# Optimization experiments

Hardware: AMD Instinct MI355X
Metric: run time of the kernel (lower is better)

## Reference

```python
"""Hybrid decoder trunk: DEPTH layers, each = RMSNorm -> four parallel causal token mixers
(short gated conv, chunked causal spatial-gating MLP, multi-scale trailing-pool mixer,
forgetting attention) fed from ONE combined input projection, each branch lifted to D_MODEL,
merged by per-channel sigmoid gates, ONE output projection, residual add; then
RMSNorm -> PEER product-key single-neuron expert FFN, residual add. Final RMSNorm.
Input x: (BATCH, SEQ, D_MODEL) float32. Output: (BATCH, SEQ, D_MODEL).
"""
import jax, jax.numpy as jnp
from jax import lax

D_MODEL = 2048
BATCH = 1
SEQ = 8192
DEPTH = 4

HEAD_DIM = 128
GROUPS = 4
BRANCH_W = GROUPS * HEAD_DIM
N_BRANCH = 4
CONV_W = 3
CHUNK = 128
POOL_WINDOWS = (2, 4, 8, 16)
Q_BLOCK = 128
PEER_HEADS = 8
PEER_KEYS = 128
PEER_N = PEER_KEYS * PEER_KEYS
PEER_DKEY = 256
PEER_HALF = PEER_DKEY // 2
PEER_TOPK = 16
TOKEN_BLOCK = 128
EPS = 1e-6

OFF_A = 0
OFF_B = OFF_A + 3 * BRANCH_W
OFF_C = OFF_B + 2 * BRANCH_W
OFF_D = OFF_C + BRANCH_W
OFF_G = OFF_D + 3 * BRANCH_W + GROUPS


def rmsnorm(x, g):
    xf = x.astype(jnp.float32)
    y = xf * lax.rsqrt(jnp.mean(xf * xf, axis=-1, keepdims=True) + EPS)
    return (y * g.astype(jnp.float32)).astype(x.dtype)


def short_conv_mixer(cols, conv_w):
    b, c, h = jnp.split(cols, 3, axis=-1)
    z = c * h
    kern = conv_w[:, None, :].astype(z.dtype)
    y = lax.conv_general_dilated(z, kern, window_strides=(1,), padding=((CONV_W - 1, 0),),
                                 dimension_numbers=('NWC', 'WIO', 'NWC'),
                                 feature_group_count=BRANCH_W)
    return b * y


def sgu_mixer(cols, norm_g, w_s, bias):
    zc = jax.nn.gelu(cols)
    u, v = jnp.split(zc, 2, axis=-1)
    v = rmsnorm(v, norm_g)
    bsz, s, _ = v.shape
    v = v.reshape(bsz, s // CHUNK, CHUNK, GROUPS, HEAD_DIM)
    mask = jnp.tril(jnp.ones((CHUNK, CHUNK), dtype=bool))
    w = jnp.where(mask[None], w_s, 0).astype(v.dtype)
    sv = jnp.einsum('gts,bcsgd->bctgd', w, v) + bias.T[:, :, None].astype(v.dtype)
    return u * sv.reshape(bsz, s, BRANCH_W)


def pool_mixer(p, pool_w, scale):
    bsz, s, _ = p.shape
    pf = p.astype(jnp.float32)
    cs = jnp.concatenate([jnp.zeros((bsz, 1, BRANCH_W), jnp.float32), jnp.cumsum(pf, axis=1)], axis=1)
    t = jnp.arange(1, s + 1, dtype=jnp.float32)
    outs = []
    for g, w in enumerate(POOL_WINDOWS):
        sl = slice(g * HEAD_DIM, (g + 1) * HEAD_DIM)
        csg = cs[..., sl]
        lag = jnp.concatenate([jnp.zeros((bsz, w - 1, HEAD_DIM), jnp.float32), csg[:, :s - w + 1]], axis=1)
        mean = (csg[:, 1:] - lag) / jnp.minimum(t, float(w))[None, :, None]
        outs.append(mean - pf[..., sl])
    pooled = jnp.stack(outs, axis=2).astype(p.dtype)
    y = jnp.einsum('bsgi,gio->bsgo', pooled, pool_w)
    return y.reshape(bsz, s, BRANCH_W) * scale


def forgetting_attention(cols, forget_b):
    bsz, s, _ = cols.shape
    q = cols[..., 0:BRANCH_W].reshape(bsz, s, GROUPS, HEAD_DIM)
    k = cols[..., BRANCH_W:2 * BRANCH_W].reshape(bsz, s, GROUPS, HEAD_DIM)
    v = cols[..., 2 * BRANCH_W:3 * BRANCH_W].reshape(bsz, s, GROUPS, HEAD_DIM)
    f_logit = cols[..., 3 * BRANCH_W:].astype(jnp.float32) + forget_b.astype(jnp.float32)
    F = jnp.cumsum(jax.nn.log_sigmoid(f_logit), axis=1)
    Fk = jnp.transpose(F, (0, 2, 1))
    nblk = s // Q_BLOCK
    qb = q.reshape(bsz, nblk, Q_BLOCK, GROUPS, HEAD_DIM).transpose(1, 0, 2, 3, 4)
    Fb = F.reshape(bsz, nblk, Q_BLOCK, GROUPS).transpose(1, 0, 3, 2)
    key_pos = jnp.arange(s)
    scale = HEAD_DIM ** -0.5

    def block(args):
        q_i, F_i, i = args
        qpos = i * Q_BLOCK + jnp.arange(Q_BLOCK)
        sc = jnp.einsum('bqhd,bkhd->bhqk', q_i, k).astype(jnp.float32) * scale
        sc = sc + F_i[..., None] - Fk[:, :, None, :]
        sc = jnp.where((qpos[:, None] >= key_pos[None, :])[None, None], sc, -jnp.inf)
        pr = jax.nn.softmax(sc, axis=-1).astype(v.dtype)
        return jnp.einsum('bhqk,bkhd->bqhd', pr, v)

    o = lax.map(block, (qb, Fb, jnp.arange(nblk)))
    return o.transpose(1, 0, 2, 3, 4).reshape(bsz, s, BRANCH_W)


def peer_ffn(h, wq, keys, u_tab, v_tab):
    bsz, s, d = h.shape
    q = (h @ wq).reshape(bsz, s, PEER_HEADS, 2, PEER_HALF)
    sc = jnp.einsum('bshpc,hpnc->bshpn', q, keys).astype(jnp.float32)
    vals, idx = lax.top_k(sc, PEER_TOPK)
    cand = vals[..., 0, :, None] + vals[..., 1, None, :]
    cand_idx = idx[..., 0, :, None] * PEER_KEYS + idx[..., 1, None, :]
    kk = PEER_TOPK * PEER_TOPK
    top_vals, top_pos = lax.top_k(cand.reshape(bsz, s, PEER_HEADS, kk), PEER_TOPK)
    expert = jnp.take_along_axis(cand_idx.reshape(bsz, s, PEER_HEADS, kk), top_pos, axis=-1)
    gate = jax.nn.softmax(top_vals, axis=-1).astype(h.dtype)
    nblk = (bsz * s) // TOKEN_BLOCK
    hb = h.reshape(nblk, TOKEN_BLOCK, d)
    eb = expert.reshape(nblk, TOKEN_BLOCK, PEER_HEADS, PEER_TOPK)
    gb = gate.reshape(nblk, TOKEN_BLOCK, PEER_HEADS, PEER_TOPK)

    def block(args):
        h_i, e_i, g_i = args
        u = u_tab[e_i]
        a = g_i * jax.nn.gelu(jnp.einsum('td,thkd->thk', h_i, u))
        return jnp.einsum('thk,thkd->td', a, v_tab[e_i])

    out = lax.map(block, (hb, eb, gb))
    return out.reshape(bsz, s, d)


def setup_inputs(seed: int = 0) -> dict:
    key = jax.random.key(seed)
    ks = jax.random.split(key, 24)
    f32 = jnp.float32
    nrm = lambda k, shape, sc: jax.random.normal(k, shape, f32) * sc
    D = D_MODEL
    x = nrm(ks[0], (BATCH, SEQ, D), 1.0)
    norm1_g = 1.0 + nrm(ks[1], (DEPTH, D), 0.05)
    w_mix = nrm(ks[2], (DEPTH, D, OFF_D + 3 * BRANCH_W), D ** -0.5)
    w_fg = nrm(ks[3], (DEPTH, D, GROUPS), 0.1 * D ** -0.5)
    w_gate = nrm(ks[4], (DEPTH, D, N_BRANCH * D), D ** -0.5)
    w_in = jnp.concatenate([w_mix, w_fg, w_gate], axis=-1)
    conv_w = nrm(ks[5], (DEPTH, CONV_W, BRANCH_W), CONV_W ** -0.5)
    sgu_norm_g = 1.0 + nrm(ks[6], (DEPTH, BRANCH_W), 0.05)
    sgu_w = nrm(ks[7], (DEPTH, GROUPS, CHUNK, CHUNK), CHUNK ** -0.5)
    sgu_b = 1.0 + nrm(ks[8], (DEPTH, GROUPS, CHUNK), 0.1)
    pool_w = nrm(ks[9], (DEPTH, GROUPS, HEAD_DIM, HEAD_DIM), HEAD_DIM ** -0.5)
    pool_scale = 1.0 + nrm(ks[10], (DEPTH, BRANCH_W), 0.1)
    forget_b = 2.0 + nrm(ks[11], (DEPTH, GROUPS), 0.5)
    w_branch = nrm(ks[12], (DEPTH, N_BRANCH, BRANCH_W, D), BRANCH_W ** -0.5)
    w_out = nrm(ks[13], (DEPTH, D, D), D ** -0.5)
    norm2_g = 1.0 + nrm(ks[14], (DEPTH, D), 0.05)
    peer_wq = nrm(ks[15], (DEPTH, D, PEER_HEADS * PEER_DKEY), D ** -0.5)
    peer_keys = nrm(ks[16], (DEPTH, PEER_HEADS, 2, PEER_KEYS, PEER_HALF), PEER_HALF ** -0.5)
    peer_u = nrm(ks[17], (DEPTH, PEER_N, D), D ** -0.5)
    peer_v = nrm(ks[18], (DEPTH, PEER_N, D), (PEER_HEADS * PEER_TOPK) ** -0.5)
    final_g = 1.0 + nrm(ks[19], (D,), 0.05)
    return {"x": x, "norm1_g": norm1_g, "w_in": w_in, "conv_w": conv_w,
            "sgu_norm_g": sgu_norm_g, "sgu_w": sgu_w, "sgu_b": sgu_b,
            "pool_w": pool_w, "pool_scale": pool_scale, "forget_b": forget_b,
            "w_branch": w_branch, "w_out": w_out, "norm2_g": norm2_g,
            "peer_wq": peer_wq, "peer_keys": peer_keys, "peer_u": peer_u,
            "peer_v": peer_v, "final_g": final_g}


def reference(x, norm1_g, w_in, conv_w, sgu_norm_g, sgu_w, sgu_b, pool_w, pool_scale,
              forget_b, w_branch, w_out, norm2_g, peer_wq, peer_keys, peer_u, peer_v, final_g):
    bsz, s, d = x.shape
    h = x
    for l in range(DEPTH):
        xn = rmsnorm(h, norm1_g[l])
        z = xn @ w_in[l]
        oa = short_conv_mixer(z[..., OFF_A:OFF_B], conv_w[l])
        ob = sgu_mixer(z[..., OFF_B:OFF_C], sgu_norm_g[l], sgu_w[l], sgu_b[l])
        oc = pool_mixer(z[..., OFF_C:OFF_D], pool_w[l], pool_scale[l])
        od = forgetting_attention(z[..., OFF_D:OFF_G], forget_b[l])
        branches = jnp.stack([oa, ob, oc, od], axis=2)
        gates = jax.nn.sigmoid(z[..., OFF_G:].reshape(bsz, s, N_BRANCH, d))
        y = jnp.einsum('bsnm,nmd->bsnd', branches, w_branch[l])
        merged = jnp.einsum('bsnd,bsnd->bsd', gates, y)
        h = h + merged @ w_out[l]
        h = h + peer_ffn(rmsnorm(h, norm2_g[l]), peer_wq[l], peer_keys[l], peer_u[l], peer_v[l])
    return rmsnorm(h, final_g)
```

## Files before the change

### kernel.hip

```cpp
#include <hip/hip_runtime.h>
#include <cstdio>
#include <cstdint>

#define LAS __attribute__((address_space(3)))
#define GAS __attribute__((address_space(1)))
typedef unsigned short bf16_t;
typedef short bf16x8 __attribute__((ext_vector_type(8)));
typedef short s16x4 __attribute__((ext_vector_type(4)));
typedef float f32x2 __attribute__((ext_vector_type(2)));
typedef float f32x4 __attribute__((ext_vector_type(4)));
typedef float f32x16 __attribute__((ext_vector_type(16)));
typedef unsigned u32x2 __attribute__((ext_vector_type(2)));
typedef unsigned u32x4 __attribute__((ext_vector_type(4)));
typedef long i64x2 __attribute__((ext_vector_type(2)));

#ifndef N_LAUNCH_MODE
#define N_LAUNCH_MODE 1
#endif

constexpr int SEQ = 8192, DM = 2048, DEPTH = 4, BWID = 512;
constexpr int NMIX = 4608, NGATE = 8192, NIN = 12800, INCOLS = 12804;
constexpr int PEER_N = 16384;
constexpr float A_SCALE = 64.f;
constexpr float V_SCALE = 16.f;
// ... 872 lines not shown
#pragma unroll
            for (int i = 0; i < 16; ++i) L[i] = cand[i];
            sort16_desc(L);
#pragma unroll
            for (int ch = 1; ch < 4; ++ch) { float C[16];
#pragma unroll
                for (int i = 0; i < 16; ++i) C[i] = cand[ch * 16 + i];
                sort16_desc(C); merge16_desc(L, C); }
        }
        float val[16]; int ex[16]; float mx = -__builtin_inff();
#pragma unroll
        for (int i = 0; i < 16; ++i) { const unsigned ab = __float_as_uint(L[i]) & 255u; const unsigned ua = __float_as_uint(A[ab >> 4]), ub = __float_as_uint(B[ab & 15]);
            val[i] = __uint_as_float(ua & ~127u) + __uint_as_float(ub & ~127u); ex[i] = (int)((ua & 127u) * 128u + (ub & 127u)); mx = fmaxf(mx, val[i]); }
        float sum = 0.f;
#pragma unroll
        for (int i = 0; i < 16; ++i) { val[i] = __expf(val[i] - mx); sum += val[i]; }
        const float inv = 1.f / sum;
        int* pi = p.pidx + (size_t)(t0 + tid) * 128 + hd * 16; float* pg = p.pgate + (size_t)(t0 + tid) * 128 + hd * 16;
#pragma unroll
        for (int i = 0; i < 16; ++i) { pi[i] = ex[i]; pg[i] = val[i] * inv; }
    }
}
__device__ __forceinline__ void vm_wait_le(int n) {
    if (n >= 19) asm volatile("s_waitcnt vmcnt(19)" ::: "memory");
    else if (n >= 16) asm volatile("s_waitcnt vmcnt(16)" ::: "memory");
    else if (n >= 15) asm volatile("s_waitcnt vmcnt(15)" ::: "memory");
    else if (n >= 12) asm volatile("s_waitcnt vmcnt(12)" ::: "memory");
    else if (n >= 8) asm volatile("s_waitcnt vmcnt(8)" ::: "memory");
    else if (n >= 4) asm volatile("s_waitcnt vmcnt(4)" ::: "memory");
    else asm volatile("s_waitcnt vmcnt(0)" ::: "memory");
}
__device__ __forceinline__ bool claim_item(unsigned* cnt, unsigned nchunk, volatile LAS unsigned* misc, int tid, int& q, int& chunk) {
    __syncthreads();
    if (tid < 64) {
        const unsigned x2 = (xb_xcc_id() & 7u) * 2u; unsigned res = 0xffffffffu;
        unsigned k = misc[1];
        for (int tries = 0; tries < 32; ++tries) {
            const unsigned qx = (x2 + k) & 15u;
            unsigned c = 0u;
            if (tid == 0) c = __hip_atomic_fetch_add(cnt + 64 * qx, 1u, __ATOMIC_RELAXED, __HIP_MEMORY_SCOPE_AGENT);
            c = __builtin_amdgcn_readfirstlane(c);
            if (c < nchunk) { res = (qx << 16) | c; break; }
            unsigned hv = 0xffffffffu;
            if (tid < 16) hv = __hip_atomic_load(cnt + 64 * ((x2 + (unsigned)tid) & 15u), __ATOMIC_RELAXED, __HIP_MEMORY_SCOPE_AGENT);
            const unsigned long long open = __ballot(hv < nchunk) & 0xffffull;
            if (open == 0ull) break;
            k = (unsigned)__builtin_ctzll(open);
        }
        if (tid == 0) { misc[0] = res; misc[1] = k; }
    }
    __syncthreads();
    const unsigned r = misc[0];
    if (r == 0xffffffffu) return false;
    q = (int)(r >> 16); chunk = (int)(r & 0xffffu); return true;
}
__device__ __forceinline__ void gather1_phase(const Params& p, int l, LAS unsigned char* lds, int rep = 0) {
    const int tid = ltid(), wid = __builtin_amdgcn_readfirstlane(tid >> 6), lane = tid & 63, r = lane & 15, c = lane >> 4;
    volatile LAS unsigned* misc = (volatile LAS unsigned*)(lds + LDS_MISC);
    unsigned* cnt = p.ctl + CW_QCNT + ((l * 2 + 0) * 2 + rep) * 16 * 64;
    if (tid == 0) misc[1] = 0u;
    LAS unsigned char* buf = lds + wid * 16384;
    LAS unsigned char* sm = lds + 131072 + wid * 2304;
    const int rowi = lane >> 3, j = lane & 7, fw = rowi >> 1, frd = (r >> 1) & 7;
    const int bk0 = (int)(uintptr_t)buf + r * 128 + ((c ^ frd) * 16), bk1 = (int)(uintptr_t)buf + r * 128 + (((4 + c) ^ frd) * 16);
    float mk[8];
#pragma unroll
    for (int g = 0; g < 8; ++g) mk[g] = ((r >> 1) == g) ? 1.f : 0.f;
    const bool odd = (r & 1) != 0;
    int q, chunk;
    const int cpos = (lbid() >> 3) % 5; bool cpend = (l + 1 < DEPTH) && rep == 0;
    bool dry = false;
    for (int ndone = 0;; ++ndone) {
        if (cpend && (dry || ndone == cpos)) { pro::conv_share(p, l + 1, 0, lds); cpend = false; }
        if (dry) break;
        if (!claim_item(cnt, (unsigned)(SEQ / (8 * TPW)), misc, tid, q, chunk)) { dry = true; if (!cpend) break; continue; }

        const int tw = chunk * (8 * TPW) + wid * TPW;
        float acc[TPW][2];
#pragma unroll
        for (int i = 0; i < TPW; ++i) { acc[i][0] = 0.f; acc[i][1] = 0.f; }
#define G1_DMAQ(Q, EN) do { _Pragma("unroll") for (int nn = 0; nn < 4; ++nn) { const int n = ((Q) & 1) * 4 + nn; const int e = (EN)[(Q) * 4 + nn]; \
                        const unsigned char* src = ub + (unsigned)((unsigned)e * 128u + (unsigned)((j ^ ((n & 1) * 4 + fw)) * 16)); \
                        __builtin_amdgcn_global_load_lds((const unsigned*)src, (LAS unsigned*)(buf + ((Q) >> 1) * 8192 + n * 1024), 16, 0, 0); } } while (0)
#define G1_CQ(Q, H0, H1, I, NEXT, EN) do { const int gga = ((Q) & 1) * 2, ga = ((Q) >> 1) * 4 + gga;     \
                        i64x2 A0a = *(const LAS i64x2*)(uintptr_t)(bk0 + ((Q) >> 1) * 8192 + gga * 2048), A1a = *(const LAS i64x2*)(uintptr_t)(bk1 + ((Q) >> 1) * 8192 + gga * 2048); \
                        i64x2 A0b = *(const LAS i64x2*)(uintptr_t)(bk0 + ((Q) >> 1) * 8192 + gga * 2048 + 2048), A1b = *(const LAS i64x2*)(uintptr_t)(bk1 + ((Q) >> 1) * 8192 + gga * 2048 + 2048); \
                        asm volatile("s_waitcnt lgkmcnt(0)" : "+v"(A0a), "+v"(A1a), "+v"(A0b), "+v"(A1b) :: "memory");     \
                        if (NEXT) G1_DMAQ(Q, EN); \
                        f32x4 Ca = __builtin_amdgcn_mfma_f32_16x16x32_fp8_fp8(A0a[0], (H0)[0], (f32x4){0.f, 0.f, 0.f, 0.f}, 0, 0, 0); \
                        f32x4 Cb = __builtin_amdgcn_mfma_f32_16x16x32_fp8_fp8(A0b[0], (H0)[0], (f32x4){0.f, 0.f, 0.f, 0.f}, 0, 0, 0); \
                        Ca = __builtin_amdgcn_mfma_f32_16x16x32_fp8_fp8(A0a[1], (H0)[1], Ca, 0, 0, 0); Cb = __builtin_amdgcn_mfma_f32_16x16x32_fp8_fp8(A0b[1], (H0)[1], Cb, 0, 0, 0); \
                        Ca = __builtin_amdgcn_mfma_f32_16x16x32_fp8_fp8(A1a[0], (H1)[0], Ca, 0, 0, 0); Cb = __builtin_amdgcn_mfma_f32_16x16x32_fp8_fp8(A1b[0], (H1)[0], Cb, 0, 0, 0); \
                        Ca = __builtin_amdgcn_mfma_f32_16x16x32_fp8_fp8(A1a[1], (H1)[1], Ca, 0, 0, 0); Cb = __builtin_amdgcn_mfma_f32_16x16x32_fp8_fp8(A1b[1], (H1)[1], Cb, 0, 0, 0); \
                        acc[I][0] = fmaf(mk[ga], odd ? Ca[2] : Ca[0], acc[I][0]); acc[I][1] = fmaf(mk[ga], odd ? Ca[3] : Ca[1], acc[I][1]); \
                        acc[I][0] = fmaf(mk[ga + 1], odd ? Cb[2] : Cb[0], acc[I][0]); acc[I][1] = fmaf(mk[ga + 1], odd ? Cb[3] : Cb[1], acc[I][1]); } while (0)
#define G1_SMALLD(SLOT, TI) do { const int* ip_ = p.pidx + (size_t)(tw + (TI)) * 128 + lane; \
                        __builtin_amdgcn_global_load_lds((const unsigned*)ip_, (LAS unsigned*)(sm + (SLOT) * 768), 4, 0, 0); \
                        __builtin_amdgcn_global_load_lds((const unsigned*)(ip_ + 64), (LAS unsigned*)(sm + (SLOT) * 768 + 256), 4, 0, 0); \
                        __builtin_amdgcn_global_load_lds((const unsigned*)(hs0 + (size_t)(TI) * DM), (LAS unsigned*)(sm + (SLOT) * 768 + 512), 4, 0, 0); } while (0)
#define G1_RDIX(SLOT, EN) do { _Pragma("unroll") for (int m = 0; m < 16; ++m) (EN)[m] = *(const LAS int*)(sm + (SLOT) * 768 + (m * 8 + rowi) * 4); } while (0)
#define G1_RDHY(SLOT, H0, H1) do { H0 = *(const LAS i64x2*)(sm + (SLOT) * 768 + 512 + c * 16); H1 = *(const LAS i64x2*)(sm + (SLOT) * 768 + 512 + 64 + c * 16); } while (0)
        {
            const int s = q;
            const unsigned char* ub = p.uS8 + ((size_t)(l * 16 + s) * PEER_N) * 128;
            const unsigned char* hs0 = p.hn8 + (size_t)tw * DM + s * 128 + (lane & 31) * 4;
            int en[16]; i64x2 hyc0, hyc1;
            G1_SMALLD(0, 0); G1_SMALLD(1, 1);
            asm volatile("s_waitcnt vmcnt(0)" ::: "memory"); __builtin_amdgcn_sched_barrier(0);
            G1_RDIX(0, en);
            G1_DMAQ(0, en); G1_DMAQ(1, en); G1_DMAQ(2, en); G1_DMAQ(3, en);
            __builtin_amdgcn_sched_barrier(0);
#pragma unroll
            for (int i = 0; i < TPW; ++i) {
#pragma unroll
                for (int qq = 0; qq < 4; ++qq) {
                    const int nyoung = 4 * ((3 - qq) + ((i + 1 < TPW) ? qq : 0)) + ((qq > 0 && i + 2 < TPW) ? 3 : 0);
                    vm_wait_le(nyoung); __builtin_amdgcn_sched_barrier(0);
                    if (qq == 0) {
                        G1_RDHY(i % 3, hyc0, hyc1);
                        if (i + 1 < TPW) G1_RDIX((i + 1) % 3, en);
                        if (i + 2 < TPW) G1_SMALLD((i + 2) % 3, i + 2);
                        __builtin_amdgcn_sched_barrier(0); }
                    G1_CQ(qq, hyc0, hyc1, i, (i + 1 < TPW), en);
                    __builtin_amdgcn_sched_barrier(0);
                }
            }
        }
#undef G1_SMALLD
#undef G1_RDIX
#undef G1_RDHY
#undef G1_DMAQ
#undef G1_CQ
        const int j0 = 16 * (r >> 1) + 4 * c + 2 * (r & 1);
#pragma unroll
        for (int i = 0; i < TPW; ++i) *(unsigned*)((bf16_t*)p.pq + ((size_t)q * SEQ + tw + i) * 128 + j0) = cvtpk(acc[i][0], acc[i][1]);
    }
}
__device__ __forceinline__ void gather_reduce_phase(const Params& p, const float* rs2, size_t gtid, size_t ngt) {
    for (size_t i = gtid; i < (size_t)SEQ * 128 / 4; i += ngt) {
        f32x4 sum = (f32x4){0.f, 0.f, 0.f, 0.f};
#pragma unroll
        for (int q = 0; q < 16; ++q) { const u32x2 w = ((const u32x2*)((const bf16_t*)p.pq + (size_t)q * SEQ * 128))[i]; sum[0] += bflo(w.x); sum[1] += bfhi(w.x); sum[2] += bflo(w.y); sum[3] += bfhi(w.y); }
        sum *= (1.0f / U_SCALE) * rs2[i >> 5];
        const f32x4 g = ((const f32x4*)p.pgate)[i];
        int w = __builtin_amdgcn_cvt_pk_fp8_f32(clamp8(A_SCALE * g[0] * gelu_t(sum[0])), clamp8(A_SCALE * g[1] * gelu_t(sum[1])), 0, false);
        w = __builtin_amdgcn_cvt_pk_fp8_f32(clamp8(A_SCALE * g[2] * gelu_t(sum[2])), clamp8(A_SCALE * g[3] * gelu_t(sum[3])), w, true);
        ((unsigned*)p.aB8)[i] = (unsigned)w;
    }
}
__device__ __forceinline__ void gather2_phase(const Params& p, int l, LAS unsigned char* lds, int rep = 0) {
    bf16_t* podst = p.po + (rep ? (size_t)SEQ * DM : (size_t)0);
    const int tid = ltid(), wid = __builtin_amdgcn_readfirstlane(tid >> 6), lane = tid & 63, r = lane & 15, c = lane >> 4;
    volatile LAS unsigned* misc = (volatile LAS unsigned*)(lds + LDS_MISC);
    unsigned* cnt = p.ctl + CW_QCNT + ((l * 2 + 1) * 2 + rep) * 16 * 64;
    if (tid == 0) misc[1] = 0u;
    LAS unsigned char* buf = lds + wid * 16384;
    LAS unsigned char* sm = lds + 131072 + wid * 2304;
    const int rowi = lane >> 3, j = lane & 7;
    const int gsw_w = ((rowi >> 1) & 1);
    const int q4 = (lane & 15) >> 2, pl = lane & 3, gl = (q4 >> 1) | ((c & 1) << 1);
    int bnb[4];
#pragma unroll
    for (int nb = 0; nb < 4; ++nb) bnb[nb] = (int)(uintptr_t)buf + (c * 8 + q4) * 128 + pl * 8 + 32 * (nb ^ gl);
    int q, chunk;
    const int cpos = (lbid() >> 3) % 5; bool cpend = (l + 1 < DEPTH) && rep == 0;
    bool dry = false;
    for (int ndone = 0;; ++ndone) {
        if (cpend && (dry || ndone == cpos)) { pro::conv_share(p, l + 1, 1, lds); cpend = false; }
        if (dry) break;
        if (!claim_item(cnt, (unsigned)(SEQ / (8 * TPW)), misc, tid, q, chunk)) { dry = true; if (!cpend) break; continue; }

        const int tw = chunk * (8 * TPW) + wid * TPW;
#define TRR(dst, base, off) asm volatile("ds_read_b64_tr_b16 %0, %1 offset:%2" : "=&v"(dst) : "v"(base), "i"(off) : "memory")
#define EV4(w0, w1) __builtin_amdgcn_perm((w1), (w0), 0x06040200u)
#define OD4(w0, w1) __builtin_amdgcn_perm((w1), (w0), 0x07050301u)
#define G2_CQ(Q, AFQ, NEXT, EN) do { u32x2 lo[4], hi[4]; \
                        TRR(lo[0], bnb[0], ((Q) >> 1) * 8192 + ((Q) & 1) * 4096); TRR(hi[0], bnb[0], ((Q) >> 1) * 8192 + ((Q) & 1) * 4096 + 512); \
                        TRR(lo[1], bnb[1], ((Q) >> 1) * 8192 + ((Q) & 1) * 4096); TRR(hi[1], bnb[1], ((Q) >> 1) * 8192 + ((Q) & 1) * 4096 + 512); \
                        TRR(lo[2], bnb[2], ((Q) >> 1) * 8192 + ((Q) & 1) * 4096); TRR(hi[2], bnb[2], ((Q) >> 1) * 8192 + ((Q) & 1) * 4096 + 512); \
                        TRR(lo[3], bnb[3], ((Q) >> 1) * 8192 + ((Q) & 1) * 4096); TRR(hi[3], bnb[3], ((Q) >> 1) * 8192 + ((Q) & 1) * 4096 + 512); \
                        asm volatile("s_waitcnt lgkmcnt(0)" ::: "memory"); __builtin_amdgcn_sched_barrier(0); \
                        if (NEXT) G2_DMAQ(Q, EN);                        \
                        _Pragma("unroll") for (int nb = 0; nb < 4; ++nb) { \
                            const long E = (long)(((unsigned long long)EV4(hi[nb].x, hi[nb].y) << 32) | EV4(lo[nb].x, lo[nb].y)), O = (long)(((unsigned long long)OD4(hi[nb].x, hi[nb].y) << 32) | OD4(lo[nb].x, lo[nb].y)); \
                            De[nb] = __builtin_amdgcn_mfma_f32_16x16x32_fp8_fp8((AFQ), E, De[nb], 0, 0, 0); Do[nb] = __builtin_amdgcn_mfma_f32_16x16x32_fp8_fp8((AFQ), O, Do[nb], 0, 0, 0); } } while (0)
#define G2_DMAQ(Q, EN) do { _Pragma("unroll") for (int nn = 0; nn < 4; ++nn) { const int n = ((Q) & 1) * 4 + nn; const int e = (EN)[(Q) * 4 + nn]; const int gsw = gsw_w | ((n & 1) << 1); \
                        const unsigned char* src = vb + (unsigned)((unsigned)e * 128u + (unsigned)(((j >> 1) ^ gsw) * 32 + (j & 1) * 16)); \
                        __builtin_amdgcn_global_load_lds((const unsigned*)src, (LAS unsigned*)(buf + ((Q) >> 1) * 8192 + n * 1024), 16, 0, 0); } } while (0)
#define G2_SMALLD(SLOT, TI) do { const int* ip_ = p.pidx + (size_t)(tw + (TI)) * 128 + lane; \
                        __builtin_amdgcn_global_load_lds((const unsigned*)ip_, (LAS unsigned*)(sm + (SLOT) * 768), 4, 0, 0); \
                        __builtin_amdgcn_global_load_lds((const unsigned*)(ip_ + 64), (LAS unsigned*)(sm + (SLOT) * 768 + 256), 4, 0, 0); \
                        __builtin_amdgcn_global_load_lds((const unsigned*)(as0 + (size_t)(TI) * 128), (LAS unsigned*)(sm + (SLOT) * 768 + 512), 4, 0, 0); } while (0)
#define G2_RDIX(SLOT, EN) do { _Pragma("unroll") for (int m = 0; m < 16; ++m) (EN)[m] = *(const LAS int*)(sm + (SLOT) * 768 + (m * 8 + rowi) * 4); } while (0)
#define G2_RDAF(SLOT, AF) do { _Pragma("unroll") for (int ks = 0; ks < 4; ++ks) (AF)[ks] = *(const LAS long*)(sm + (SLOT) * 768 + 512 + ks * 32 + c * 8); } while (0)
        {
            const int s = q;
            const unsigned char* vb = p.vS8 + ((size_t)(l * 16 + s) * PEER_N) * 128;
            const unsigned char* as0 = p.aB8 + (size_t)tw * 128 + (lane & 31) * 4;
            int en[16]; long af[4]; unsigned pend[4];
#pragma unroll
            for (int k = 0; k < 4; ++k) pend[k] = 0u;
            G2_SMALLD(0, 0); G2_SMALLD(1, 1);
            asm volatile("s_waitcnt vmcnt(0)" ::: "memory"); __builtin_amdgcn_sched_barrier(0);
            G2_RDIX(0, en);
            G2_DMAQ(0, en); G2_DMAQ(1, en); G2_DMAQ(2, en); G2_DMAQ(3, en);
            __builtin_amdgcn_sched_barrier(0);
            int sc = 0, sn = 1, s2 = 2;
#pragma unroll 1
            for (int i = 0; i < TPW; ++i) {
                const int t = tw + i;
                f32x4 De[4], Do[4];
#pragma unroll
                for (int nb = 0; nb < 4; ++nb) { De[nb] = (f32x4){0.f, 0.f, 0.f, 0.f}; Do[nb] = (f32x4){0.f, 0.f, 0.f, 0.f}; }
#pragma unroll
                for (int qq = 0; qq < 4; ++qq) {
                    if (qq == 0) vm_wait_le(12);
                    else if (i == TPW - 1) vm_wait_le(4 * (3 - qq) + 4);
                    else if (i >= 1 && i <= TPW - 3) vm_wait_le(19);
                    else vm_wait_le(15);
                    __builtin_amdgcn_sched_barrier(0);
                    if (qq == 0) {
                        G2_RDAF(sc, af);
                        if (i + 1 < TPW) G2_RDIX(sn, en);
                        if (i + 2 < TPW) G2_SMALLD(s2, i + 2);
                        if (i > 0 && c == 0) {
#pragma unroll
                            for (int nb = 0; nb < 4; ++nb) *(unsigned*)(podst + (size_t)(t - 1) * DM + s * 128 + nb * 32 + 2 * r) = pend[nb]; }
                        asm volatile("" ::: "memory"); __builtin_amdgcn_sched_barrier(0); }
                    G2_CQ(qq, af[qq], (i + 1 < TPW), en);
                    __builtin_amdgcn_sched_barrier(0);
                }
#pragma unroll
                for (int nb = 0; nb < 4; ++nb) pend[nb] = cvtpk(De[nb][0] * (1.0f / (V_SCALE * A_SCALE)), Do[nb][0] * (1.0f / (V_SCALE * A_SCALE)));
                { const int tmp = sc; sc = sn; sn = s2; s2 = tmp; }
            }
            if (c == 0) {
#pragma unroll
                for (int nb = 0; nb < 4; ++nb) *(unsigned*)(podst + (size_t)(tw + TPW - 1) * DM + s * 128 + nb * 32 + 2 * r) = pend[nb]; }
        }
#undef G2_CQ
#undef G2_DMAQ
#undef G2_SMALLD
#undef G2_RDIX
#undef G2_RDAF
#undef EV4
#undef OD4
#undef TRR
    }
}
}

namespace pro {
__device__ __forceinline__ void tr_item(const float* W, int ldw, int K, bf16_t* WT, int nblk, int item, LAS float* scr, int lane) {
    const int kb = item / nblk, nb = item % nblk, k0 = 64 * kb, n0 = 32 * nb;
    const int kr = lane >> 3, nq = (lane & 7) * 4;
    f32x4 v[8];
#pragma unroll
    for (int i = 0; i < 8; ++i) v[i] = *(const f32x4*)(W + (size_t)(k0 + 8 * i + kr) * ldw + n0 + nq);
#pragma unroll
    for (int i = 0; i < 8; ++i) { LAS float* d = scr + (8 * i + kr) * 33 + nq; d[0] = v[i][0]; d[1] = v[i][1]; d[2] = v[i][2]; d[3] = v[i][3]; }
    asm volatile("s_waitcnt lgkmcnt(0)" ::: "memory");
    const int c = lane & 7;
#pragma unroll
    for (int j = 0; j < 4; ++j) { const int n = (lane >> 3) + 8 * j; const LAS float* s = scr + (8 * c) * 33 + n;
        u32x4 o; o.x = pk2(s[0 * 33], s[1 * 33]); o.y = pk2(s[2 * 33], s[3 * 33]); o.z = pk2(s[4 * 33], s[5 * 33]); o.w = pk2(s[6 * 33], s[7 * 33]);
        *(u32x4*)(WT + (size_t)(n0 + n) * K + k0 + 8 * c) = o; }
    asm volatile("s_waitcnt lgkmcnt(0)" ::: "memory");
}
__device__ __forceinline__ void tr_item2(const float* W, int ldw, int K, bf16_t* WT, int nblk2, int item, LAS float* scr, int lane) {
    const int kb = item / nblk2, nb = item % nblk2, k0 = 64 * kb, n0 = 64 * nb;
    const int kr = lane >> 3, nq = (lane & 7) * 4, c = lane & 7;
    f32x4 v[2][8];
#pragma unroll
    for (int h = 0; h < 2; ++h)
#pragma unroll
        for (int i = 0; i < 8; ++i) v[h][i] = *(const f32x4*)(W + (size_t)(k0 + 8 * i + kr) * ldw + n0 + 32 * h + nq);
#pragma unroll
    for (int h = 0; h < 2; ++h) {
#pragma unroll
        for (int i = 0; i < 8; ++i) { LAS float* d = scr + (8 * i + kr) * 33 + nq; d[0] = v[h][i][0]; d[1] = v[h][i][1]; d[2] = v[h][i][2]; d[3] = v[h][i][3]; }
        asm volatile("s_waitcnt lgkmcnt(0)" ::: "memory");
#pragma unroll
        for (int j = 0; j < 4; ++j) { const int n = (lane >> 3) + 8 * j; const LAS float* sp = scr + (8 * c) * 33 + n;
            u32x4 o; o.x = pk2(sp[0 * 33], sp[1 * 33]); o.y = pk2(sp[2 * 33], sp[3 * 33]); o.z = pk2(sp[4 * 33], sp[5 * 33]); o.w = pk2(sp[6 * 33], sp[7 * 33]);
            *(u32x4*)(WT + (size_t)(n0 + 32 * h + n) * K + k0 + 8 * c) = o; }
        asm volatile("s_waitcnt lgkmcnt(0)" ::: "memory");
    }
}
__device__ __forceinline__ void cvt_stream(const float* src, bf16_t* dst, size_t n8, size_t gtid, size_t ngt) {
    for (size_t i = gtid; i < n8; i += ngt) { const f32x4 a = ((const f32x4*)src)[2 * i], b = ((const f32x4*)src)[2 * i + 1];
        u32x4 o; o.x = pk2(a[0], a[1]); o.y = pk2(a[2], a[3]); o.z = pk2(b[0], b[1]); o.w = pk2(b[2], b[3]); ((u32x4*)dst)[i] = o; }
}
__device__ __forceinline__ void cvt_sliced(const float* src, bf16_t* dst, size_t gtid, size_t ngt) {
    for (size_t i = gtid; i < (size_t)DEPTH * PEER_N * DM / 8; i += ngt) { const f32x4 a = ((const f32x4*)src)[2 * i], b = ((const f32x4*)src)[2 * i + 1];
        const size_t k8 = i & 255, le = i >> 8, e = le & (PEER_N - 1), l = le >> 14;
        u32x4 o; o.x = pk2(a[0], a[1]); o.y = pk2(a[2], a[3]); o.z = pk2(b[0], b[1]); o.w = pk2(b[2], b[3]);
        *(u32x4*)(dst + (((l * 32 + (k8 >> 3)) * PEER_N + e) * 64 + (k8 & 7) * 8)) = o; }
}
__device__ __forceinline__ void cvt_sliced_fp8(const float* src, unsigned char* dst, float scale, size_t gtid, size_t ngt) {
    const size_t n4 = (size_t)DEPTH * PEER_N * DM / 4;
    for (size_t i0 = gtid; i0 < n4; i0 += 4 * ngt) {
        f32x4 v[4];
#pragma unroll
        for (int u = 0; u < 4; ++u) { const size_t i = i0 + u * ngt; if (i < n4) v[u] = ((const f32x4*)src)[i]; }
#pragma unroll
        for (int u = 0; u < 4; ++u) { const size_t i = i0 + u * ngt; if (i < n4) {
            const size_t k4 = i & 511, le = i >> 9, e = le & (PEER_N - 1), l = le >> 14;
            int w = __builtin_amdgcn_cvt_pk_fp8_f32(clamp8(v[u][0] * scale), clamp8(v[u][1] * scale), 0, false); w = __builtin_amdgcn_cvt_pk_fp8_f32(clamp8(v[u][2] * scale), clamp8(v[u][3] * scale), w, true);
            *(unsigned*)(dst + (((l * 16 + (k4 >> 5)) * PEER_N + e) * 128 + (k4 & 31) * 4)) = (unsigned)w; } }
    }
}
constexpr int I_MIX = 32 * 72, I_GATE = 32 * 128, I_BR = 8 * 32, I_SQ = 32 * 32, I_PW = 2 * 2;
constexpr int I_LAYER = I_MIX + I_GATE + 4 * I_BR + 2 * I_SQ + 4 * I_PW;
constexpr int CVT_CHUNKS = 4096;
constexpr int NTW = I_LAYER + 2 * CVT_CHUNKS;
constexpr int NWG_ITEMS = (NTW + 15) / 16;
__device__ __forceinline__ void cvt_chunk_fp8(const float* src, unsigned char* dst, float scale, size_t g0, int lane) {
    f32x4 v[2][8];
#pragma unroll
    for (int u = 0; u < 8; ++u) v[0][u] = ((const f32x4*)src)[g0 + u * 64 + lane];
#pragma unroll
    for (int b = 0; b < 4; ++b) {
        if (b + 1 < 4) {
#pragma unroll
            for (int u = 0; u < 8; ++u) v[(b + 1) & 1][u] = ((const f32x4*)src)[g0 + (b + 1) * 512 + u * 64 + lane]; }
#pragma unroll
        for (int u = 0; u < 8; ++u) { const size_t i = g0 + b * 512 + u * 64 + lane; const f32x4 x = v[b & 1][u];
            const size_t k4 = i & 511, le = i >> 9, e = le & (PEER_N - 1), l = le >> 14;
            int w = __builtin_amdgcn_cvt_pk_fp8_f32(clamp8(x[0] * scale), clamp8(x[1] * scale), 0, false); w = __builtin_amdgcn_cvt_pk_fp8_f32(clamp8(x[2] * scale), clamp8(x[3] * scale), w, true);
            *(unsigned*)(dst + (((l * 16 + (k4 >> 5)) * PEER_N + e) * 128 + (k4 & 31) * 4)) = (unsigned)w; }
    }
}
__device__ __forceinline__ void conv_wave_item(const Params& p, int l, int w, LAS float* scr, int lane) {
    if (w >= NTW) return;
    if (w >= I_LAYER) { const int c = w - I_LAYER, tbl = c / CVT_CHUNKS, chunk = c % CVT_CHUNKS;
        const size_t g0 = (size_t)l * PEER_N * DM / 4 + (size_t)chunk * 2048;
        if (tbl == 0) cvt_chunk_fp8(p.peer_u, p.uS8, U_SCALE, g0, lane); else cvt_chunk_fp8(p.peer_v, p.vS8, V_SCALE, g0, lane);
        return; }
    int r = w;
    const float* win = p.w_in + (size_t)l * DM * INCOLS; bf16_t* wint = p.WinT + (size_t)l * NIN * DM;
    if (r < I_MIX) { tr_item2(win, INCOLS, DM, wint, 72, r, scr, lane); return; } r -= I_MIX;
    if (r < I_GATE) { tr_item2(win + NMIX + 4, INCOLS, DM, wint + (size_t)NMIX * DM, 128, r, scr, lane); return; } r -= I_GATE;
    if (r < 4 * I_BR) { const int n = r / I_BR; tr_item2(p.w_branch + ((size_t)l * 4 + n) * BWID * DM, DM, BWID, p.WbT + ((size_t)l * 4 + n) * DM * BWID, 32, r % I_BR, scr, lane); return; } r -= 4 * I_BR;
    if (r < I_SQ) { tr_item2(p.w_out + (size_t)l * DM * DM, DM, DM, p.WoT + (size_t)l * DM * DM, 32, r, scr, lane); return; } r -= I_SQ;
    if (r < I_SQ) { tr_item2(p.peer_wq + (size_t)l * DM * DM, DM, DM, p.WqT + (size_t)l * DM * DM, 32, r, scr, lane); return; } r -= I_SQ;
    { const int g = r / I_PW; tr_item2(p.pool_w + ((size_t)l * 4 + g) * 128 * 128, 128, 128, p.poolWT + ((size_t)l * 4 + g) * 128 * 128, 2, r % I_PW, scr, lane); }
}
__device__ __forceinline__ void conv_share(const Params& p, int L, int half, LAS unsigned char* lds) {
    const int tid = ltid(), wid = __builtin_amdgcn_readfirstlane(tid >> 6), lane = tid & 63;
    const int ngw = (int)gridDim.x * NWAVES, gw = lbid() * NWAVES + wid;
    LAS float* scr = (LAS float*)(lds + wid * 16384);
#pragma unroll 1
    for (int w = gw + half * ngw; w < NTW; w += 2 * ngw) conv_wave_item(p, L, w, scr, lane);
}
__device__ __forceinline__ void prologue(const Params& p, int vb, int nvb, LAS unsigned char* lds) {
    const int tid = ltid(), wid = __builtin_amdgcn_readfirstlane(tid >> 6), lane = tid & 63;
    const int gw = vb * NWAVES + wid, ngw = nvb * NWAVES;
    LAS float* scr = (LAS float*)(lds + wid * 16384);
    for (int w = gw; w < NTW; w += ngw) conv_wave_item(p, 0, w, scr, lane);
    const size_t gtid = (size_t)vb * NTHREADS + tid, ngt = (size_t)nvb * NTHREADS;
    cvt_stream(p.peer_keys, p.keysB, (size_t)DEPTH * 8 * 2 * 128 * 128 / 8, gtid, ngt);
    for (size_t i = gtid; i < (size_t)DEPTH * 4 * 128 * 128; i += ngt) { const int s = (int)(i & 127), t = (int)((i >> 7) & 127); p.sguW[i] = (bf16_t)(s <= t ? f2bf(p.sgu_w[i]) : 0u); }
    for (size_t i = gtid; i < (size_t)DEPTH * 4 * DM; i += ngt) { const int k = (int)(i % DM), g = (int)((i / DM) & 3), l = (int)(i / (4 * DM)); p.wfg[i] = p.w_in[((size_t)l * DM + k) * INCOLS + NMIX + g]; }
}
}

#define XB_CW_BAR   4096
#define XB_TMO      128
#define XB_XCNT(j)  (256  + 64 * (j))
#define XB_XSUB(j)  (1280 + 64 * (j))
#define XB_XGEN(j)  (2304 + 64 * (j))
#define XB_TOP      3328
#define XB_TOPGEN   3392
#define XCD_BAR_WORDS 3456
#define XB_SPIN_CAP (1u << 18)
__device__ __forceinline__ unsigned xb_ld(unsigned* p)              { return __hip_atomic_load(p, __ATOMIC_RELAXED, __HIP_MEMORY_SCOPE_AGENT); }
__device__ __forceinline__ unsigned xb_add(unsigned* p, unsigned v) { return __hip_atomic_fetch_add(p, v, __ATOMIC_RELAXED, __HIP_MEMORY_SCOPE_AGENT); }
#define XB_SPIN(cond, bar) do { unsigned _sp = 0; while (cond) { __builtin_amdgcn_s_sleep(1); \
    if ((++_sp & 255u) == 0u) { if (xb_ld(&(bar)[XB_TMO])) break; if (_sp > XB_SPIN_CAP) { atomicAdd(&(bar)[XB_TMO], 1u); break; } } } } while (0)
struct XcdBarrier { unsigned* bar; unsigned x; volatile LAS unsigned* st; };
__device__ __forceinline__ XcdBarrier xcd_barrier_post(unsigned* bar, volatile LAS unsigned* st) {
    XcdBarrier b; b.bar = bar; b.x = xb_xcc_id(); b.st = st;
    if (threadIdx.x == 0) (void)xb_add(&bar[XB_XCNT(b.x)], 1u);
    return b;
}
__device__ __forceinline__ void xcd_barrier_complete(unsigned* bar, unsigned x, unsigned& nloc, unsigned& nx) {
    const unsigned G = gridDim.x * gridDim.y * gridDim.z;
    unsigned sum, cnt, mine, sp = 0u;
    for (;;) {
        sum = 0u; cnt = 0u; mine = 0u;
#pragma unroll
        for (unsigned j = 0; j < 16; ++j) { const unsigned c = xb_ld(&bar[XB_XCNT(j)]); sum += c; cnt += (c > 0u) ? 1u : 0u; mine = (j == x) ? c : mine; }
        if (sum == G) break;
        __builtin_amdgcn_s_sleep(1);
        if ((++sp & 255u) == 0u) { if (xb_ld(&bar[XB_TMO])) break; if (sp > XB_SPIN_CAP) { atomicAdd(&bar[XB_TMO], 1u); break; } }
    }
    nloc = mine > 0u ? mine : 1u; nx = cnt > 0u ? cnt : 1u;
}
__device__ __forceinline__ void xcd_barrier(const XcdBarrier& b) {
    asm volatile("s_waitcnt vmcnt(0)" ::: "memory");
    __syncthreads();
    if (threadIdx.x == 0) {
        const unsigned long long wsv = ((const LAS unsigned long long*)((LAS unsigned char*)b.st - LDS_BARW + LDS_PTAB))[19];
        const unsigned wlo = __builtin_amdgcn_readfirstlane((unsigned)wsv), whi = __builtin_amdgcn_readfirstlane((unsigned)(wsv >> 32));
        unsigned* bar = (unsigned*)(GAS unsigned*)((((unsigned long long)whi << 32) | wlo) + WS_CTL + (size_t)XB_CW_BAR * 4);
        __builtin_amdgcn_s_waitcnt(0);
        unsigned nloc = b.st[0], nx = b.st[1];
        if (nloc == 0u) { xcd_barrier_complete(bar, b.x, nloc, nx); b.st[0] = nloc; b.st[1] = nx; }
        const unsigned old = xb_add(&bar[XB_XSUB(b.x)], 1u);
        const unsigned gen = old / nloc;
        if (old + 1u == (gen + 1u) * nloc) {
            __builtin_amdgcn_fence(__ATOMIC_RELEASE, "agent");
            asm volatile("s_waitcnt vmcnt(0)" ::: "memory");
            const unsigned og = xb_add(&bar[XB_TOP], 1u);
            const unsigned tg = og / nx;
            if (og + 1u == (tg + 1u) * nx) xb_add(&bar[XB_TOPGEN], 1u);
            else XB_SPIN(xb_ld(&bar[XB_TOPGEN]) == tg, bar);
            __builtin_amdgcn_fence(__ATOMIC_ACQUIRE, "agent");
            xb_add(&bar[XB_XGEN(b.x)], 1u);
            asm volatile("s_waitcnt vmcnt(0)" ::: "memory");
        } else {
            XB_SPIN(xb_ld(&bar[XB_XGEN(b.x)]) == gen, bar);
            __builtin_amdgcn_fence(__ATOMIC_ACQUIRE, "agent");
            asm volatile("s_waitcnt vmcnt(0)" ::: "memory");
        }
    }
    __syncthreads();
}

constexpr int NPH_LAYER = 9, NPHASES = 2 + DEPTH * NPH_LAYER;
constexpr int CW_BAR = XB_CW_BAR;


template <class T> __device__ __forceinline__ T* ldptr(const LAS unsigned long long* ptab, int i) {
    const unsigned long long v = ptab[i];
    const unsigned lo = __builtin_amdgcn_readfirstlane((unsigned)v), hi = __builtin_amdgcn_readfirstlane((unsigned)(v >> 32));
// ... 158 lines not shown
```

Measured before the change: 4.426 ms.

## Software-pipeline fp8 expert-table conversion and defer DMA issue after MFMA compute

The PEER gather kernels now issue the next quarter's LDS DMA after the MFMA block rather than before it. In G1 the lgkmcnt wait moves to the end of the compute block. The inter-layer weight conversion in conv_share is split: transpose items stay as before, and the fp32-to-fp8 expert-table conversion runs as a triple-buffered register pipeline that keeps several global loads in flight while earlier blocks convert and store. This aims to hide memory latency in both paths, at the cost of more live registers and a changed ordering of LDS reads versus the DMA writes that overwrite those buffers.

```diff
diff --git a/kernel.hip b/kernel.hip
--- a/kernel.hip
+++ b/kernel.hip
@@ -978,18 +978,17 @@
 #define G1_DMAQ(Q, EN) do { _Pragma("unroll") for (int nn = 0; nn < 4; ++nn) { const int n = ((Q) & 1) * 4 + nn; const int e = (EN)[(Q) * 4 + nn]; \
                         const unsigned char* src = ub + (unsigned)((unsigned)e * 128u + (unsigned)((j ^ ((n & 1) * 4 + fw)) * 16)); \
                         __builtin_amdgcn_global_load_lds((const unsigned*)src, (LAS unsigned*)(buf + ((Q) >> 1) * 8192 + n * 1024), 16, 0, 0); } } while (0)
-#define G1_CQ(Q, H0, H1, I, NEXT, EN) do { const int gga = ((Q) & 1) * 2, ga = ((Q) >> 1) * 4 + gga;     \
-                        i64x2 A0a = *(const LAS i64x2*)(uintptr_t)(bk0 + ((Q) >> 1) * 8192 + gga * 2048), A1a = *(const LAS i64x2*)(uintptr_t)(bk1 + ((Q) >> 1) * 8192 + gga * 2048); \
-                        i64x2 A0b = *(const LAS i64x2*)(uintptr_t)(bk0 + ((Q) >> 1) * 8192 + gga * 2048 + 2048), A1b = *(const LAS i64x2*)(uintptr_t)(bk1 + ((Q) >> 1) * 8192 + gga * 2048 + 2048); \
-                        asm volatile("s_waitcnt lgkmcnt(0)" : "+v"(A0a), "+v"(A1a), "+v"(A0b), "+v"(A1b) :: "memory");     \
-                        if (NEXT) G1_DMAQ(Q, EN); \
+#define G1_CQ(Q, H0, H1, I) do { const int gga = ((Q) & 1) * 2, ga = ((Q) >> 1) * 4 + gga;     \
+                        const i64x2 A0a = *(const LAS i64x2*)(uintptr_t)(bk0 + ((Q) >> 1) * 8192 + gga * 2048), A1a = *(const LAS i64x2*)(uintptr_t)(bk1 + ((Q) >> 1) * 8192 + gga * 2048); \
+                        const i64x2 A0b = *(const LAS i64x2*)(uintptr_t)(bk0 + ((Q) >> 1) * 8192 + gga * 2048 + 2048), A1b = *(const LAS i64x2*)(uintptr_t)(bk1 + ((Q) >> 1) * 8192 + gga * 2048 + 2048); \
                         f32x4 Ca = __builtin_amdgcn_mfma_f32_16x16x32_fp8_fp8(A0a[0], (H0)[0], (f32x4){0.f, 0.f, 0.f, 0.f}, 0, 0, 0); \
                         f32x4 Cb = __builtin_amdgcn_mfma_f32_16x16x32_fp8_fp8(A0b[0], (H0)[0], (f32x4){0.f, 0.f, 0.f, 0.f}, 0, 0, 0); \
                         Ca = __builtin_amdgcn_mfma_f32_16x16x32_fp8_fp8(A0a[1], (H0)[1], Ca, 0, 0, 0); Cb = __builtin_amdgcn_mfma_f32_16x16x32_fp8_fp8(A0b[1], (H0)[1], Cb, 0, 0, 0); \
                         Ca = __builtin_amdgcn_mfma_f32_16x16x32_fp8_fp8(A1a[0], (H1)[0], Ca, 0, 0, 0); Cb = __builtin_amdgcn_mfma_f32_16x16x32_fp8_fp8(A1b[0], (H1)[0], Cb, 0, 0, 0); \
                         Ca = __builtin_amdgcn_mfma_f32_16x16x32_fp8_fp8(A1a[1], (H1)[1], Ca, 0, 0, 0); Cb = __builtin_amdgcn_mfma_f32_16x16x32_fp8_fp8(A1b[1], (H1)[1], Cb, 0, 0, 0); \
                         acc[I][0] = fmaf(mk[ga], odd ? Ca[2] : Ca[0], acc[I][0]); acc[I][1] = fmaf(mk[ga], odd ? Ca[3] : Ca[1], acc[I][1]); \
-                        acc[I][0] = fmaf(mk[ga + 1], odd ? Cb[2] : Cb[0], acc[I][0]); acc[I][1] = fmaf(mk[ga + 1], odd ? Cb[3] : Cb[1], acc[I][1]); } while (0)
+                        acc[I][0] = fmaf(mk[ga + 1], odd ? Cb[2] : Cb[0], acc[I][0]); acc[I][1] = fmaf(mk[ga + 1], odd ? Cb[3] : Cb[1], acc[I][1]); \
+                        asm volatile("s_waitcnt lgkmcnt(0)" ::: "memory"); } while (0)
 #define G1_SMALLD(SLOT, TI) do { const int* ip_ = p.pidx + (size_t)(tw + (TI)) * 128 + lane; \
                         __builtin_amdgcn_global_load_lds((const unsigned*)ip_, (LAS unsigned*)(sm + (SLOT) * 768), 4, 0, 0); \
                         __builtin_amdgcn_global_load_lds((const unsigned*)(ip_ + 64), (LAS unsigned*)(sm + (SLOT) * 768 + 256), 4, 0, 0); \
@@ -1017,7 +1016,8 @@
                         if (i + 1 < TPW) G1_RDIX((i + 1) % 3, en);
                         if (i + 2 < TPW) G1_SMALLD((i + 2) % 3, i + 2);
                         __builtin_amdgcn_sched_barrier(0); }
-                    G1_CQ(qq, hyc0, hyc1, i, (i + 1 < TPW), en);
+                    G1_CQ(qq, hyc0, hyc1, i);
+                    if (i + 1 < TPW) G1_DMAQ(qq, en);
                     __builtin_amdgcn_sched_barrier(0);
                 }
             }
@@ -1070,13 +1070,12 @@
 #define TRR(dst, base, off) asm volatile("ds_read_b64_tr_b16 %0, %1 offset:%2" : "=&v"(dst) : "v"(base), "i"(off) : "memory")
 #define EV4(w0, w1) __builtin_amdgcn_perm((w1), (w0), 0x06040200u)
 #define OD4(w0, w1) __builtin_amdgcn_perm((w1), (w0), 0x07050301u)
-#define G2_CQ(Q, AFQ, NEXT, EN) do { u32x2 lo[4], hi[4]; \
+#define G2_CQ(Q, AFQ) do { u32x2 lo[4], hi[4]; \
                         TRR(lo[0], bnb[0], ((Q) >> 1) * 8192 + ((Q) & 1) * 4096); TRR(hi[0], bnb[0], ((Q) >> 1) * 8192 + ((Q) & 1) * 4096 + 512); \
                         TRR(lo[1], bnb[1], ((Q) >> 1) * 8192 + ((Q) & 1) * 4096); TRR(hi[1], bnb[1], ((Q) >> 1) * 8192 + ((Q) & 1) * 4096 + 512); \
                         TRR(lo[2], bnb[2], ((Q) >> 1) * 8192 + ((Q) & 1) * 4096); TRR(hi[2], bnb[2], ((Q) >> 1) * 8192 + ((Q) & 1) * 4096 + 512); \
                         TRR(lo[3], bnb[3], ((Q) >> 1) * 8192 + ((Q) & 1) * 4096); TRR(hi[3], bnb[3], ((Q) >> 1) * 8192 + ((Q) & 1) * 4096 + 512); \
                         asm volatile("s_waitcnt lgkmcnt(0)" ::: "memory"); __builtin_amdgcn_sched_barrier(0); \
-                        if (NEXT) G2_DMAQ(Q, EN);                        \
                         _Pragma("unroll") for (int nb = 0; nb < 4; ++nb) { \
                             const long E = (long)(((unsigned long long)EV4(hi[nb].x, hi[nb].y) << 32) | EV4(lo[nb].x, lo[nb].y)), O = (long)(((unsigned long long)OD4(hi[nb].x, hi[nb].y) << 32) | OD4(lo[nb].x, lo[nb].y)); \
                             De[nb] = __builtin_amdgcn_mfma_f32_16x16x32_fp8_fp8((AFQ), E, De[nb], 0, 0, 0); Do[nb] = __builtin_amdgcn_mfma_f32_16x16x32_fp8_fp8((AFQ), O, Do[nb], 0, 0, 0); } } while (0)
@@ -1123,7 +1122,8 @@
 #pragma unroll
                             for (int nb = 0; nb < 4; ++nb) *(unsigned*)(podst + (size_t)(t - 1) * DM + s * 128 + nb * 32 + 2 * r) = pend[nb]; }
                         asm volatile("" ::: "memory"); __builtin_amdgcn_sched_barrier(0); }
-                    G2_CQ(qq, af[qq], (i + 1 < TPW), en);
+                    G2_CQ(qq, af[qq]);
+                    if (i + 1 < TPW) G2_DMAQ(qq, en);
                     __builtin_amdgcn_sched_barrier(0);
                 }
 #pragma unroll
@@ -1242,12 +1242,41 @@
     if (r < I_SQ) { tr_item2(p.peer_wq + (size_t)l * DM * DM, DM, DM, p.WqT + (size_t)l * DM * DM, 32, r, scr, lane); return; } r -= I_SQ;
     { const int g = r / I_PW; tr_item2(p.pool_w + ((size_t)l * 4 + g) * 128 * 128, 128, 128, p.poolWT + ((size_t)l * 4 + g) * 128 * 128, 2, r % I_PW, scr, lane); }
 }
+__device__ __forceinline__ void cs_load(const Params& p, int L, int w0, int stp, int B, f32x4 (&v)[8], int lane) {
+    const int c = w0 + (B >> 2) * stp - I_LAYER, tbl = c / CVT_CHUNKS, chunk = c % CVT_CHUNKS;
+    const size_t g0 = (size_t)L * PEER_N * DM / 4 + (size_t)chunk * 2048 + (size_t)(B & 3) * 512;
+    const f32x4* src = (const f32x4*)(tbl ? p.peer_v : p.peer_u);
+#pragma unroll
+    for (int u = 0; u < 8; ++u) v[u] = src[g0 + u * 64 + lane];
+}
+__device__ __forceinline__ void cs_store(const Params& p, int L, int w0, int stp, int B, const f32x4 (&v)[8], int lane) {
+    const int c = w0 + (B >> 2) * stp - I_LAYER, tbl = c / CVT_CHUNKS, chunk = c % CVT_CHUNKS;
+    const size_t g0 = (size_t)L * PEER_N * DM / 4 + (size_t)chunk * 2048 + (size_t)(B & 3) * 512;
+    unsigned char* dst = tbl ? p.vS8 : p.uS8; const float scale = tbl ? V_SCALE : U_SCALE;
+#pragma unroll
+    for (int u = 0; u < 8; ++u) { const size_t i = g0 + u * 64 + lane; const f32x4 x = v[u];
+        const size_t k4 = i & 511, le = i >> 9, e = le & (PEER_N - 1), l = le >> 14;
+        int w = __builtin_amdgcn_cvt_pk_fp8_f32(clamp8(x[0] * scale), clamp8(x[1] * scale), 0, false); w = __builtin_amdgcn_cvt_pk_fp8_f32(clamp8(x[2] * scale), clamp8(x[3] * scale), w, true);
+        *(unsigned*)(dst + (((l * 16 + (k4 >> 5)) * PEER_N + e) * 128 + (k4 & 31) * 4)) = (unsigned)w; }
+}
 __device__ __forceinline__ void conv_share(const Params& p, int L, int half, LAS unsigned char* lds) {
     const int tid = ltid(), wid = __builtin_amdgcn_readfirstlane(tid >> 6), lane = tid & 63;
-    const int ngw = (int)gridDim.x * NWAVES, gw = lbid() * NWAVES + wid;
+    const int ngw = (int)gridDim.x * NWAVES, gw = lbid() * NWAVES + wid, stp = 2 * ngw;
     LAS float* scr = (LAS float*)(lds + wid * 16384);
+    int w = gw + half * ngw;
 #pragma unroll 1
-    for (int w = gw + half * ngw; w < NTW; w += 2 * ngw) conv_wave_item(p, L, w, scr, lane);
+    for (; w < I_LAYER; w += stp) conv_wave_item(p, L, w, scr, lane);
+    const int nB = (w < NTW) ? 4 * ((NTW - 1 - w) / stp + 1) : 0;
+    f32x4 va[8], vb[8], vc[8];
+    if (nB > 0) cs_load(p, L, w, stp, 0, va, lane);
+    if (nB > 1) cs_load(p, L, w, stp, 1, vb, lane);
+#pragma unroll 1
+    for (int B = 0; B < nB; B += 3) {
+        if (B + 2 < nB) cs_load(p, L, w, stp, B + 2, vc, lane);
+        cs_store(p, L, w, stp, B, va, lane);
+        if (B + 1 < nB) { if (B + 3 < nB) cs_load(p, L, w, stp, B + 3, va, lane); cs_store(p, L, w, stp, B + 1, vb, lane); }
+        if (B + 2 < nB) { if (B + 4 < nB) cs_load(p, L, w, stp, B + 4, vb, lane); cs_store(p, L, w, stp, B + 2, vc, lane); }
+    }
 }
 __device__ __forceinline__ void prologue(const Params& p, int vb, int nvb, LAS unsigned char* lds) {
     const int tid = ltid(), wid = __builtin_amdgcn_readfirstlane(tid >> 6), lane = tid & 63;
```

Result: no change. 4.422 ms (-0.1%).
